# Kernel tuning notes

Hardware: AMD Instinct MI355X
Metric: run time of the kernel (lower is better)

The kernel has to match this reference:

```python
import functools
import jax, jax.numpy as jnp
from jax import lax
import numpy as np

D_MODEL = 1024
BATCH = 8
SEQ = 8192
DEPTH = 1
DEC_BATCH = 8
DEC_SEQ = 32
PAST_LEN = 4096

CHUNK = 64
H_A = 4
DK_A = 128
DV_A = 256
GATE_RANK = 16
GATE_TAU = 16.0
H_B = 8
HD_B = 64
BAND_CHUNKS = 8
REL_CLIP = 128
D_FF = 2816
CONV_W = 3
PLE_DIM = 256
EPS = 1e-6

QK_A = H_A * DK_A
V_A = H_A * DV_A
W_B = H_B * HD_B
REACH = BAND_CHUNKS * CHUNK
IN_SIZES = (QK_A, QK_A, V_A, V_A, GATE_RANK, W_B, W_B, W_B, D_MODEL, D_MODEL)
N_IN = sum(IN_SIZES)


def rms_norm(x, g):
    xf = x.astype(jnp.float32)
    y = xf * lax.rsqrt(jnp.mean(xf * xf, axis=-1, keepdims=True) + EPS) * g.astype(jnp.float32)
    return y.astype(x.dtype)


def split_cols(z):
    idx = np.cumsum(IN_SIZES)[:-1].tolist()
    return jnp.split(z, idx, axis=-1)


def gla_branch(q, k, v, r, alr, w_a2, b_a2, g_gla, s0, block):
    B, T, _ = q.shape
    n = T // block
    f32 = jnp.float32
    log_a = jax.nn.log_sigmoid((alr @ w_a2 + b_a2).astype(f32)) / GATE_TAU

    def to_blocks(t, e):
        return t.astype(f32).reshape(B, n, block, H_A, e).transpose(1, 0, 3, 2, 4)

    qb = to_blocks(q, DK_A) * DK_A ** -0.5
    kb = to_blocks(k, DK_A)
    vb = to_blocks(v, DV_A)
    ab = to_blocks(log_a, DK_A)
    mask = jnp.tril(jnp.ones((block, block), dtype=bool))[:, :, None]

    def step(S, inp):
        qi, ki, vi, ai = inp
        b = jnp.cumsum(ai, axis=2)
        decay = jnp.exp(jnp.where(mask, b[:, :, :, None, :] - b[:, :, None, :, :], -jnp.inf))
        scores = jnp.einsum('bhic,bhjc,bhijc->bhij', qi, ki, decay)
        o = (jnp.einsum('bhij,bhjv->bhiv', scores, vi)
             + jnp.einsum('bhic,bhcv->bhiv', qi * jnp.exp(b), S))
        bl = b[:, :, -1]
        S = (jnp.exp(bl)[..., None] * S
             + jnp.einsum('bhjc,bhjv->bhcv', ki * jnp.exp(bl[:, :, None] - b), vi))
        return S, o

    s_fin, o = lax.scan(step, s0.astype(f32), (qb, kb, vb, ab))
    o = o.transpose(1, 0, 3, 2, 4).reshape(B, T, H_A, DV_A)
    o = o * lax.rsqrt(jnp.mean(o * o, axis=-1, keepdims=True) + EPS)
    o = o.reshape(B, T, V_A) * g_gla.astype(f32)
    o = o.astype(q.dtype) * jax.nn.silu(r)
    return o, s_fin.astype(s0.dtype)


def band_attend(q, k, v, q_pos, k_pos, rel_bias):
    s = jnp.einsum('bqhe,bkhe->bhqk', q, k).astype(jnp.float32) * HD_B ** -0.5
    rel = jnp.clip(q_pos[:, None] - k_pos[None, :], -REL_CLIP, REL_CLIP) + REL_CLIP
    bias = rel_bias.astype(jnp.float32)[:, rel]
    qc = q_pos // CHUNK
    kc = k_pos // CHUNK
    vis = ((k_pos[None, :] >= 0) & (kc[None, :] <= qc[:, None])
           & (kc[None, :] >= qc[:, None] - BAND_CHUNKS))
    s = jnp.where(vis, s + bias, -jnp.inf)
    p = jax.nn.softmax(s, axis=-1)
    return jnp.einsum('bhqk,bkhe->bqhe', p.astype(v.dtype), v)


def attn_prompt(q, k, v, rel_bias):
    B, T, _ = q.shape
    qh = q.reshape(B, T, H_B, HD_B)
    kh = k.reshape(B, T, H_B, HD_B)
    vh = v.reshape(B, T, H_B, HD_B)
    pad = ((0, 0), (REACH, 0), (0, 0), (0, 0))
    kp = jnp.pad(kh, pad)
    vp = jnp.pad(vh, pad)

    def one_chunk(c):
        start = c * CHUNK
        qc = lax.dynamic_slice_in_dim(qh, start, CHUNK, axis=1)
        kc = lax.dynamic_slice_in_dim(kp, start, REACH + CHUNK, axis=1)
        vc = lax.dynamic_slice_in_dim(vp, start, REACH + CHUNK, axis=1)
        q_pos = start + jnp.arange(CHUNK, dtype=jnp.int32)
        k_pos = start - REACH + jnp.arange(REACH + CHUNK, dtype=jnp.int32)
        return band_attend(qc, kc, vc, q_pos, k_pos, rel_bias)

    o = lax.map(one_chunk, jnp.arange(T // CHUNK, dtype=jnp.int32))
    o = o.transpose(1, 0, 2, 3, 4).reshape(B, T, W_B)
    keep = min(REACH, T)
    return o, kh[:, T - keep:], vh[:, T - keep:]


def attn_sample(q, k, v, rel_bias, cache_k, cache_v):
    B, T, _ = q.shape
    qh = q.reshape(B, T, H_B, HD_B)
    kh = k.reshape(B, T, H_B, HD_B)
    vh = v.reshape(B, T, H_B, HD_B)
    lc = cache_k.shape[1]
    k_all = jnp.concatenate([cache_k.astype(kh.dtype), kh], axis=1)
    v_all = jnp.concatenate([cache_v.astype(vh.dtype), vh], axis=1)
    k_pos = jnp.concatenate([PAST_LEN - lc + jnp.arange(lc, dtype=jnp.int32),
                             PAST_LEN + jnp.arange(T, dtype=jnp.int32)])
    q_pos = PAST_LEN + jnp.arange(T, dtype=jnp.int32)
    o = band_attend(qh, k_all, v_all, q_pos, k_pos, rel_bias)
    return o.reshape(B, T, W_B), kh, vh


def conv_ffn(h, conv_s0, w_up, conv_w, conv_b, w_down):
    T = h.shape[1]
    a, g = jnp.split(h @ w_up, [D_FF], axis=-1)
    gx = jnp.concatenate([conv_s0.astype(g.dtype), g], axis=1)
    gc = conv_b + sum(conv_w[i] * gx[:, i:i + T] for i in range(CONV_W))
    y = (jax.nn.gelu(gc) * a) @ w_down
    return y, gx[:, T:]


def layer_forward(x, pe, attn_fn, gla_s0, gla_block, conv_s0, w):
    (g_pre_mix, w_in, w_a2, b_a2, g_gla, rel_bias, w_br_a, w_br_b, w_out, g_post_mix,
     g_pre_ffn, w_up, conv_w, conv_b, w_down, g_post_ffn,
     g_pre_ple, w_ple_gate, w_ple, g_post_ple) = w
    h = rms_norm(x, g_pre_mix)
    qa, ka, va, ra, alr, qb, kb, vb, ga, gb = split_cols(h @ w_in)
    oa, s_gla = gla_branch(qa, ka, va, ra, alr, w_a2, b_a2, g_gla, gla_s0, gla_block)
    ob, k_rows, v_rows = attn_fn(qb, kb, vb, rel_bias)
    mix = (jax.nn.sigmoid(ga) * (oa @ w_br_a) + jax.nn.sigmoid(gb) * (ob @ w_br_b)) @ w_out
    x = x + rms_norm(mix, g_post_mix)
    f, conv_new = conv_ffn(rms_norm(x, g_pre_ffn), conv_s0, w_up, conv_w, conv_b, w_down)
    x = x + rms_norm(f, g_post_ffn)
    gate = jax.nn.sigmoid(rms_norm(x, g_pre_ple) @ w_ple_gate)
    x = x + rms_norm(gate * (pe @ w_ple), g_post_ple)
    return x, k_rows, v_rows, s_gla, conv_new


def setup_inputs(seed: int = 0) -> dict:
    key = jax.random.key(seed)
    ks = iter(jax.random.split(key, 32))
    nrm = lambda shape, scale: scale * jax.random.normal(next(ks), shape, jnp.float32)
    gain = lambda shape: 1.0 + nrm(shape, 0.01)
    lc = min(REACH, PAST_LEN)
    return {
        'x_prompt': nrm((BATCH, SEQ, D_MODEL), 1.0),
        'x_sample': nrm((DEC_BATCH, DEC_SEQ, D_MODEL), 1.0),
        'cache_attn_k': nrm((DEPTH, DEC_BATCH, lc, H_B, HD_B), 1.0),
        'cache_attn_v': nrm((DEPTH, DEC_BATCH, lc, H_B, HD_B), 1.0),
        'state_gla': nrm((DEPTH, DEC_BATCH, H_A, DK_A, DV_A), 1.0),
        'state_conv': nrm((DEPTH, DEC_BATCH, CONV_W - 1, D_FF), 1.0),
        'p_prompt': nrm((DEPTH, BATCH, SEQ, PLE_DIM), 1.0),
        'p_sample': nrm((DEPTH, DEC_BATCH, DEC_SEQ, PLE_DIM), 1.0),
        'g_pre_mix': gain((DEPTH, D_MODEL)),
        'w_in': nrm((DEPTH, D_MODEL, N_IN), D_MODEL ** -0.5),
        'w_a2': nrm((DEPTH, GATE_RANK, QK_A), GATE_RANK ** -0.5),
        'b_a2': nrm((DEPTH, QK_A), 0.1),
        'g_gla': gain((DEPTH, V_A)),
        'rel_bias': nrm((DEPTH, H_B, 2 * REL_CLIP + 1), 0.1),
        'w_br_a': nrm((DEPTH, V_A, D_MODEL), V_A ** -0.5),
        'w_br_b': nrm((DEPTH, W_B, D_MODEL), W_B ** -0.5),
        'w_out': nrm((DEPTH, D_MODEL, D_MODEL), D_MODEL ** -0.5),
        'g_post_mix': gain((DEPTH, D_MODEL)),
        'g_pre_ffn': gain((DEPTH, D_MODEL)),
        'w_up': nrm((DEPTH, D_MODEL, 2 * D_FF), D_MODEL ** -0.5),
        'conv_w': nrm((DEPTH, CONV_W, D_FF), CONV_W ** -0.5),
        'conv_b': nrm((DEPTH, D_FF), 0.02),
        'w_down': nrm((DEPTH, D_FF, D_MODEL), D_FF ** -0.5),
        'g_post_ffn': gain((DEPTH, D_MODEL)),
        'g_pre_ple': gain((DEPTH, D_MODEL)),
        'w_ple_gate': nrm((DEPTH, D_MODEL, D_MODEL), D_MODEL ** -0.5),
        'w_ple': nrm((DEPTH, PLE_DIM, D_MODEL), PLE_DIM ** -0.5),
        'g_post_ple': gain((DEPTH, D_MODEL)),
    }


def reference(x_prompt, x_sample, cache_attn_k, cache_attn_v, state_gla, state_conv,
              p_prompt, p_sample, g_pre_mix, w_in, w_a2, b_a2, g_gla, rel_bias,
              w_br_a, w_br_b, w_out, g_post_mix, g_pre_ffn, w_up, conv_w, conv_b,
              w_down, g_post_ffn, g_pre_ple, w_ple_gate, w_ple, g_post_ple):
    bp = x_prompt.shape[0]
    ts = x_sample.shape[1]
    yp, ys = x_prompt, x_sample
    kp_l, vp_l, sp_l, cp_l, ks_l, vs_l, ss_l, cs_l = [], [], [], [], [], [], [], []
    for l in range(DEPTH):
        w = (g_pre_mix[l], w_in[l], w_a2[l], b_a2[l], g_gla[l], rel_bias[l], w_br_a[l],
             w_br_b[l], w_out[l], g_post_mix[l], g_pre_ffn[l], w_up[l], conv_w[l],
             conv_b[l], w_down[l], g_post_ffn[l], g_pre_ple[l], w_ple_gate[l], w_ple[l],
             g_post_ple[l])
        yp, kp, vp, sp, cp = layer_forward(
            yp, p_prompt[l], attn_prompt,
            jnp.zeros((bp, H_A, DK_A, DV_A), jnp.float32), CHUNK,
            jnp.zeros((bp, CONV_W - 1, D_FF), yp.dtype), w)
        ys, ks, vs, ss, cs = layer_forward(
            ys, p_sample[l],
            functools.partial(attn_sample, cache_k=cache_attn_k[l], cache_v=cache_attn_v[l]),
            state_gla[l], ts, state_conv[l], w)
        kp_l.append(kp); vp_l.append(vp); sp_l.append(sp); cp_l.append(cp)
        ks_l.append(ks); vs_l.append(vs); ss_l.append(ss); cs_l.append(cs)
    return (yp, ys,
            jnp.stack(kp_l), jnp.stack(vp_l), jnp.stack(sp_l), jnp.stack(cp_l),
            jnp.stack(ks_l), jnp.stack(vs_l), jnp.stack(ss_l), jnp.stack(cs_l))
```

## Files before the change

kernel.hip:

```cpp
#include <hip/hip_runtime.h>
#include <hip/hip_cooperative_groups.h>
#include <cstdio>
#include <cstdint>
namespace cg = cooperative_groups;

#define LAS __attribute__((address_space(3)))
typedef unsigned short bf16_t;
typedef short bf16x8 __attribute__((ext_vector_type(8)));
typedef float f32x4 __attribute__((ext_vector_type(4)));
typedef float f32x2 __attribute__((ext_vector_type(2)));
typedef unsigned u32x4 __attribute__((ext_vector_type(4)));
typedef unsigned u32x2 __attribute__((ext_vector_type(2)));
typedef __bf16 bf16x2_t __attribute__((ext_vector_type(2)));

constexpr int DM = 1024, TP = 65536, TSMP = 256, TT = TP + TSMP, SEQ = 8192;
constexpr int DFF = 2816;
constexpr int ZP = 6656;
constexpr int ZQA = 0, ZKA = 512, ZVA = 1024, ZRA = 2048, ZQB = 3072, ZKB = 3584, ZVB = 4096, ZGA = 4608, ZGB = 5632;
constexpr float EPS = 1e-6f;
constexpr float LOG2E = 1.4426950408889634f;
constexpr size_t O_YP = 0, O_YS = 67108864, O_KP = 67371008, O_VP = 69468160, O_SP = 71565312, O_CP = 72613888,
                 O_KS = 72658944, O_VS = 72790016, O_SS = 72921088, O_CS = 73969664;
constexpr size_t MiB = 1u << 20;
constexpr size_t WS_WIN = 0, WS_WBRA = 14 * MiB, WS_WBRB = 16 * MiB, WS_WOUT = 17 * MiB, WS_WUP = 19 * MiB, WS_WDN = 30 * MiB,
                 WS_WPG = 36 * MiB, WS_WPLE = 38 * MiB;
constexpr size_t WS_Z = 40 * MiB;
constexpr size_t WS_B2 = 876 * MiB;
constexpr size_t WS_SSQ = 1005 * MiB;
constexpr size_t WS_CTL = 1010 * MiB;
constexpr size_t WS_NEED = 1011 * MiB;
constexpr size_t WS_B3 = WS_Z;
constexpr size_t WS_ACT = WS_Z + 130 * MiB;
constexpr size_t WS_PB = WS_Z + 490 * MiB;
constexpr size_t WS_E = WS_Z + 530 * MiB;
constexpr size_t YO_B1 = 0;
constexpr size_t YO_PS = 130 * MiB;
constexpr size_t YO_DL = 164 * MiB;
constexpr size_t YO_ALR = 168 * MiB;

__device__ __forceinline__ float bf2f(bf16_t b) { return __uint_as_float(((unsigned)b) << 16); }
__device__ __forceinline__ unsigned pk2(float lo, float hi) { f32x2 v = {lo, hi}; bf16x2_t b = __builtin_convertvector(v, bf16x2_t); return __builtin_bit_cast(unsigned, b); }
__device__ __forceinline__ float lo2f(unsigned u) { return __uint_as_float(u << 16); }
__device__ __forceinline__ float hi2f(unsigned u) { return __uint_as_float(u & 0xffff0000u); }
__device__ __forceinline__ float fsigmoid(float x) { return __builtin_amdgcn_rcpf(1.0f + __builtin_amdgcn_exp2f(-x * LOG2E)); }
__device__ __forceinline__ float wave_sum(float v) {
#pragma unroll
    for (int o = 1; o < 64; o <<= 1) v += __shfl_xor(v, o);
    return v;
}
#define LDS_WAIT() asm volatile("s_waitcnt lgkmcnt(0)" ::: "memory")
#define BLOCK_SYNC() __syncthreads()

namespace pg8 {
// ... 255 lines not shown
                        const int t = trow0 + r;
                        if (r >= 2 && t < SEQ) {
                            *(u32x2*)(ACT + (size_t)(bq * SEQ + t) * DFF + ch0 + 4 * n) = w;
                            if (t >= SEQ - 2) *(f32x4*)(out + O_CP + (size_t)(bq * 2 + (t - (SEQ - 2))) * DFF + ch0 + 4 * n) = acc[ai][1][m][n];
                        }
                    }
                    asm volatile("" ::: "memory");
                }
        }
        asm volatile("s_waitcnt lgkmcnt(0)" ::: "memory"); __builtin_amdgcn_s_barrier(); asm volatile("" ::: "memory");
    }
};
#undef PG8_BAR
}

constexpr int NWAVES = 8, NTHR = 512;
constexpr int RING_BYTES = 131072, XB_OFF = RING_BYTES, LDS_BYTES = 147456;

struct Args {
    const float* in[28]; float* out; unsigned char* ws; int ph_lo, ph_hi;
};
struct Frame {
    LAS unsigned char* lds; int tid, lane, wave, vcu, G;
};
__device__ __forceinline__ void fresh(Frame& F) { int t = threadIdx.x; asm volatile("" : "+v"(t)); F.tid = t; F.lane = t & 63; F.wave = __builtin_amdgcn_readfirstlane(t >> 6); }

__device__ __forceinline__ void transpose_item(const float* W, int ldw, int K, bf16_t* WT, int k0, int c_src, int r_dst, int nvalid, LAS float* scr, int lane) {
#pragma unroll 8
    for (int i = 0; i < 32; ++i) { const int kk = 2 * i + (lane >> 5); const int c = lane & 31; scr[kk * 33 + c] = (c < nvalid) ? W[(size_t)(k0 + kk) * ldw + c_src + c] : 0.f; }
    LDS_WAIT(); asm volatile("" ::: "memory");
// ... 88 lines not shown

__device__ __forceinline__ void gla_prepass_item(const Args& a, Frame& F, int item) {
    const int n = item & 127, h = (item >> 7) & 3, b = item >> 9;
    const size_t row0 = (size_t)b * SEQ + 64 * n;
    bf16_t* Z = (bf16_t*)(a.ws + WS_Z);
    const float* alr = (const float*)((unsigned char*)a.out + YO_ALR);
    bf16_t* PS = (bf16_t*)((unsigned char*)a.out + YO_PS) + (size_t)item * 4096;
    float* DL = (float*)((unsigned char*)a.out + YO_DL) + (size_t)item * 128;
    LAS float* AL = (LAS float*)(F.lds);
    LAS float* WA = (LAS float*)(F.lds + 4096);
    LAS float* BA = (LAS float*)(F.lds + 12288);
    LAS float* GS = (LAS float*)(F.lds + 12800);
    LAS bf16_t* QL = (LAS bf16_t*)(F.lds + 16384);
    LAS bf16_t* KL = (LAS bf16_t*)(F.lds + 16384 + 17408);
    LAS bf16_t* VL = (LAS bf16_t*)(F.lds + 16384 + 2 * 17408);
    const int tid = F.tid;
    if (tid < 256) *(LAS f32x4*)(AL + tid * 4) = *(const f32x4*)(alr + row0 * 16 + tid * 4);
    { const int r = tid >> 5, c4 = (tid & 31) * 4; *(LAS f32x4*)(WA + r * 128 + c4) = *(const f32x4*)(a.in[10] + (size_t)r * 512 + h * 128 + c4); }
    if (tid < 128) BA[tid] = a.in[11][h * 128 + tid];
#pragma unroll
    for (int i = 0; i < 4; ++i) { const int c = tid + 512 * i; const int t = c >> 5, d8 = (c & 31) * 8;
        *(LAS u32x4*)(VL + t * 264 + d8) = *(const u32x4*)(Z + (row0 + t) * ZP + ZVA + h * 256 + d8); }
    BLOCK_SYNC();
    const int c = tid & 127, tg = tid >> 7;
    float cs[16];
    {
        float wv[16];
#pragma unroll
        for (int r = 0; r < 16; ++r) wv[r] = WA[r * 128 + c];
        const float bb = BA[c];
        float run = 0.f;
#pragma unroll
        for (int i = 0; i < 16; ++i) {
            const int t = tg * 16 + i; float d = bb;
#pragma unroll
            for (int r4 = 0; r4 < 4; ++r4) { const f32x4 av = *(const LAS f32x4*)(AL + t * 16 + r4 * 4); d += av.x * wv[r4 * 4] + av.y * wv[r4 * 4 + 1] + av.z * wv[r4 * 4 + 2] + av.w * wv[r4 * 4 + 3]; }
            run += log_sigmoid(d) * (1.0f / 16.0f); cs[i] = run;
        }
        GS[tg * 128 + c] = run;
    }
    BLOCK_SYNC();
    {
        float off = 0.f;
#pragma unroll
        for (int g2 = 0; g2 < 3; ++g2) if (g2 < tg) off += GS[g2 * 128 + c];
#pragma unroll
        for (int i = 0; i < 16; ++i) {
            const int t = tg * 16 + i; const float bcum = cs[i] + off;
            const float eb = __builtin_amdgcn_exp2f(bcum * LOG2E), enb = __builtin_amdgcn_exp2f(-bcum * LOG2E);
            const float q = bf2f(Z[(row0 + t) * ZP + ZQA + h * 128 + c]), k = bf2f(Z[(row0 + t) * ZP + ZKA + h * 128 + c]);
            QL[t * 136 + c] = (bf16_t)(pk2(q * eb, 0.f) & 0xffffu); KL[t * 136 + c] = (bf16_t)(pk2(k * enb, 0.f) & 0xffffu);
            if (t == 63) DL[c] = eb;
        }
    }
    BLOCK_SYNC();
    {
        const int lr = F.lane & 15, g = F.lane >> 4, mt = F.wave >> 1;
#pragma unroll
        for (int jj = 0; jj < 2; ++jj) {
            const int jt = 2 * (F.wave & 1) + jj;
            f32x4 s = {0.f, 0.f, 0.f, 0.f};
#pragma unroll
            for (int ks = 0; ks < 4; ++ks) {
                const bf16x8 kf = *(const LAS bf16x8*)(KL + (16 * jt + lr) * 136 + 32 * ks + 8 * g);
                const bf16x8 qf = *(const LAS bf16x8*)(QL + (16 * mt + lr) * 136 + 32 * ks + 8 * g);
// ... 15 lines not shown
        unsigned e[8];
#pragma unroll
        for (int q = 0; q < 8; ++q) e[q] = KL[(8 * t8 + q) * 136 + ch];
        u32x4 w; w.x = e[0] | (e[1] << 16); w.y = e[2] | (e[3] << 16); w.z = e[4] | (e[5] << 16); w.w = e[6] | (e[7] << 16);
        *(u32x4*)(Z + (row0 + (ch >> 1)) * ZP + ZKA + h * 128 + (ch & 1) * 64 + 8 * t8) = w; }
#pragma unroll
    for (int i = 0; i < 4; ++i) { const int cc = tid + 512 * i; const int dv = cc >> 3, t8 = cc & 7;
        unsigned e[8];
#pragma unroll
        for (int q = 0; q < 8; ++q) e[q] = VL[(8 * t8 + q) * 264 + dv];
        u32x4 w; w.x = e[0] | (e[1] << 16); w.y = e[2] | (e[3] << 16); w.z = e[4] | (e[5] << 16); w.w = e[6] | (e[7] << 16);
        *(u32x4*)(Z + (row0 + (dv >> 2)) * ZP + ZVA + h * 256 + (dv & 3) * 64 + 8 * t8) = w; }
    BLOCK_SYNC();
}

__device__ __forceinline__ void gla_chain(const Args& a, Frame& F, int b, int h) {
    bf16_t* Z = (bf16_t*)(a.ws + WS_Z);
    const bf16_t* PSg = (const bf16_t*)((unsigned char*)a.out + YO_PS);
    const float* DLg = (const float*)((unsigned char*)a.out + YO_DL);
    constexpr int BUFB = 45056;
    LAS float* XS = (LAS float*)(F.lds + 2 * BUFB);
    LAS float* DLs = (LAS float*)(F.lds + 2 * BUFB + 4096);
    const int tid = F.tid, lane = F.lane, w = F.wave, lr = lane & 15, g = lane >> 4;
    const float* ggla = a.in[12] + h * 256;
    float gg[2]; gg[0] = ggla[32 * w + lr]; gg[1] = ggla[32 * w + 16 + lr];
    f32x4 S[8][2];
#pragma unroll
    for (int mt = 0; mt < 8; ++mt) { S[mt][0] = (f32x4){0.f, 0.f, 0.f, 0.f}; S[mt][1] = (f32x4){0.f, 0.f, 0.f, 0.f}; }
    u32x4 sq[2], sk[2], sp; f32x4 sd = {0.f, 0.f, 0.f, 0.f}; bf16x8 Vn[2][2], Vf[2][2];
#define GC_LOAD(nn) do { const size_t r0_ = (size_t)b * SEQ + 64 * (nn); const int item_ = (b * 4 + h) * 128 + (nn); \
        _Pragma("unroll") for (int i_ = 0; i_ < 2; ++i_) { const int c_ = tid + 512 * i_; \
            sq[i_] = *(const u32x4*)(Z + (r0_ + (c_ >> 4)) * ZP + ZQA + h * 128 + 8 * (c_ & 15)); \
            const int ch_ = c_ >> 3; sk[i_] = *(const u32x4*)(Z + (r0_ + (ch_ >> 1)) * ZP + ZKA + h * 128 + (ch_ & 1) * 64 + 8 * (c_ & 7)); } \
        sp = *(const u32x4*)(PSg + (size_t)item_ * 4096 + (tid >> 3) * 64 + 8 * (tid & 7)); \
        if (tid < 32) sd = *(const f32x4*)(DLg + (size_t)item_ * 128 + 4 * tid); \
        _Pragma("unroll") for (int nt_ = 0; nt_ < 2; ++nt_) _Pragma("unroll") for (int ks_ = 0; ks_ < 2; ++ks_) { const int dv_ = 32 * w + 16 * nt_ + lr; \
            Vn[nt_][ks_] = *(const bf16x8*)(Z + (r0_ + (dv_ >> 2)) * ZP + ZVA + h * 256 + (dv_ & 3) * 64 + 32 * ks_ + 8 * g); } } while (0)
#define GC_STORE(bufi) do { LAS unsigned char* B_ = F.lds + (bufi) * BUFB; \
        _Pragma("unroll") for (int i_ = 0; i_ < 2; ++i_) { const int c_ = tid + 512 * i_; \
            *(LAS u32x4*)(B_ + ((c_ >> 4) * 136 + 8 * (c_ & 15)) * 2) = sq[i_]; \
            *(LAS u32x4*)(B_ + 17408 + ((c_ >> 3) * 72 + 8 * (c_ & 7)) * 2) = sk[i_]; } \
        *(LAS u32x4*)(B_ + 17408 + 18432 + ((tid >> 3) * 72 + 8 * (tid & 7)) * 2) = sp; \
        if (tid < 32) *(LAS f32x4*)(DLs + (bufi) * 128 + 4 * tid) = sd; } while (0)
    GC_LOAD(0); GC_STORE(0);
#pragma unroll
    for (int nt = 0; nt < 2; ++nt) { Vf[nt][0] = Vn[nt][0]; Vf[nt][1] = Vn[nt][1]; }
    BLOCK_SYNC();
    for (int n = 0; n < 128; ++n) {
        const int bi = n & 1;
        const size_t row0 = (size_t)b * SEQ + 64 * n;
        if (n + 1 < 128) GC_LOAD(n + 1);
        const LAS bf16_t* QL = (const LAS bf16_t*)(F.lds + bi * BUFB);
        const LAS bf16_t* KT = (const LAS bf16_t*)(F.lds + bi * BUFB + 17408);
        const LAS bf16_t* PL = (const LAS bf16_t*)(F.lds + bi * BUFB + 17408 + 18432);
        f32x4 o[4][2];
#pragma unroll
        for (int mt = 0; mt < 4; ++mt) { o[mt][0] = (f32x4){0.f, 0.f, 0.f, 0.f}; o[mt][1] = (f32x4){0.f, 0.f, 0.f, 0.f}; }
#pragma unroll
        for (int ks = 0; ks < 2; ++ks)
#pragma unroll
            for (int mt = 0; mt < 4; ++mt) {
                const bf16x8 pf = *(const LAS bf16x8*)(PL + (16 * mt + lr) * 72 + 32 * ks + 8 * g);
                o[mt][0] = __builtin_amdgcn_mfma_f32_16x16x32_bf16(pf, Vf[0][ks], o[mt][0], 0, 0, 0);
                o[mt][1] = __builtin_amdgcn_mfma_f32_16x16x32_bf16(pf, Vf[1][ks], o[mt][1], 0, 0, 0);
            }
        if (n + 1 < 128) GC_STORE(bi ^ 1);
#pragma unroll
        for (int s = 0; s < 4; ++s) {
            bf16x8 sb[2];
#pragma unroll
            for (int nt = 0; nt < 2; ++nt) { u32x4 t; t.x = pk2(S[2 * s][nt][0], S[2 * s][nt][1]); t.y = pk2(S[2 * s][nt][2], S[2 * s][nt][3]); t.z = pk2(S[2 * s + 1][nt][0], S[2 * s + 1][nt][1]); t.w = pk2(S[2 * s + 1][nt][2], S[2 * s + 1][nt][3]); sb[nt] = __builtin_bit_cast(bf16x8, t); }
#pragma unroll
            for (int mt = 0; mt < 4; ++mt) {
                const bf16x8 qf = *(const LAS bf16x8*)(QL + (16 * mt + lr) * 136 + 32 * s + 8 * g);
                o[mt][0] = __builtin_amdgcn_mfma_f32_16x16x32_bf16(qf, sb[0], o[mt][0], 0, 0, 0);
                o[mt][1] = __builtin_amdgcn_mfma_f32_16x16x32_bf16(qf, sb[1], o[mt][1], 0, 0, 0);
            }
        }
#pragma unroll
        for (int mt = 0; mt < 8; ++mt) {
#pragma unroll
            for (int ks = 0; ks < 2; ++ks) {
                const bf16x8 kf = *(const LAS bf16x8*)(KT + (16 * mt + lr) * 72 + 32 * ks + 8 * g);
                S[mt][0] = __builtin_amdgcn_mfma_f32_16x16x32_bf16(kf, Vf[0][ks], S[mt][0], 0, 0, 0);
                S[mt][1] = __builtin_amdgcn_mfma_f32_16x16x32_bf16(kf, Vf[1][ks], S[mt][1], 0, 0, 0);
            }
            const f32x4 dd = *(const LAS f32x4*)(DLs + bi * 128 + 16 * mt + 4 * g);
            S[mt][0] = S[mt][0] * dd; S[mt][1] = S[mt][1] * dd;
        }
#pragma unroll
        for (int mt = 0; mt < 4; ++mt)
#pragma unroll
            for (int i = 0; i < 4; ++i) {
                float p = o[mt][0][i] * o[mt][0][i] + o[mt][1][i] * o[mt][1][i];
                p += __shfl_xor(p, 1); p += __shfl_xor(p, 2); p += __shfl_xor(p, 4); p += __shfl_xor(p, 8);
                if (lr == 0) XS[(bi * 64 + 16 * mt + 4 * g + i) * 8 + w] = p;
            }
        BLOCK_SYNC();
#pragma unroll
        for (int mt = 0; mt < 4; ++mt)
#pragma unroll
            for (int i = 0; i < 4; ++i) {
                const int tok = 16 * mt + 4 * g + i;
                const f32x4 x0 = *(const LAS f32x4*)(XS + (bi * 64 + tok) * 8), x1 = *(const LAS f32x4*)(XS + (bi * 64 + tok) * 8 + 4);
                const float tot = ((x0.x + x0.y) + (x0.z + x0.w)) + ((x1.x + x1.y) + (x1.z + x1.w));
                const float rstd = 1.0f / sqrtf(tot * (1.0f / 256.0f) + EPS);
#pragma unroll
                for (int nt = 0; nt < 2; ++nt) {
                    bf16_t* rp = Z + (row0 + tok) * ZP + ZRA + h * 256 + 32 * w + 16 * nt + lr;
                    const float r = bf2f(*rp);
                    const float v = o[mt][nt][i] * rstd * gg[nt] * (r * fsigmoid(r));
                    *rp = (bf16_t)(pk2(v, 0.f) & 0xffffu);
                }
            }
#pragma unroll
        for (int nt = 0; nt < 2; ++nt) { Vf[nt][0] = Vn[nt][0]; Vf[nt][1] = Vn[nt][1]; }
    }
#undef GC_LOAD
#undef GC_STORE
    float* so = a.out + O_SP + (size_t)(b * 4 + h) * 128 * 256;
    int lr2 = lr, g2 = g; asm volatile("" : "+v"(lr2), "+v"(g2));
#pragma unroll
    for (int mt = 0; mt < 8; ++mt)
#pragma unroll
        for (int nt = 0; nt < 2; ++nt)
#pragma unroll
            for (int i = 0; i < 4; ++i) so[(size_t)(16 * mt + 4 * g2 + i) * 256 + 32 * w + 16 * nt + lr2] = S[mt][nt][i];
    BLOCK_SYNC();
}

__device__ __forceinline__ void gla_sample_item(const Args& a, Frame& F, int bs, int h) {
    bf16_t* Z = (bf16_t*)(a.ws + WS_Z);
    const float* alr = (const float*)((unsigned char*)a.out + YO_ALR);
    const size_t row0 = (size_t)TP + 32 * bs;
    LAS float* GA = (LAS float*)(F.lds);
    LAS float* KL = (LAS float*)(F.lds + 16384);
    LAS float* QL = (LAS float*)(F.lds + 32768);
    LAS float* OL = (LAS float*)(F.lds + 49152);
    const int tid = F.tid;
    {
        const int c = tid & 127, tg = tid >> 7;
        float wv[16];
#pragma unroll
// ... 208 lines not shown
    F.lds = (LAS unsigned char*)lds_raw;
    F.tid = threadIdx.x; F.lane = F.tid & 63; F.wave = __builtin_amdgcn_readfirstlane(F.tid >> 6);
    F.G = gridDim.x; { const int bx = blockIdx.x; F.vcu = (F.G % 8 == 0) ? (bx % 8) * (F.G / 8) + bx / 8 : bx; }
    unsigned char* ws = a.ws; unsigned char* yo = (unsigned char*)a.out;
    bf16_t* Z = (bf16_t*)(ws + WS_Z);
    bf16_t* B1 = (bf16_t*)(yo + YO_B1); bf16_t* B2 = (bf16_t*)(ws + WS_B2); bf16_t* B3 = (bf16_t*)(ws + WS_B3);
    float* SSQ = (float*)(ws + WS_SSQ);
    const int lo = a.ph_lo, hi = a.ph_hi;
#define IN(k) (lo <= (k) && (k) < hi)
#define SEAM(k) do { if (IN(k) && IN((k) + 1)) { if ((k) == 0) grid.sync(); else grid_bar((unsigned*)(ws + WS_CTL) + 64 * (k), (unsigned)F.G); } } while (0)
    pg8::StaticOrder S;

    fresh(F);
    if (IN(0)) p0_prologue(a, F);
    SEAM(0);
    if (IN(1)) {
        pg8::Gemm g{B1, (const bf16_t*)(ws + WS_WIN), DM, DM, 0}; S.init(257, 27, F.G, (int)blockIdx.x);
        pg8::EpiZ E{Z, (float*)(yo + YO_ALR), a.out};
        pg8::gemm_phase(F.lds, g, S, E);
    }
    SEAM(1);
    fresh(F);
    if (IN(2)) { for (int it = F.vcu; it < 4096; it += F.G) gla_prepass_item(a, F, it); }
    SEAM(2);
    fresh(F);
    if (IN(3)) {
        if (F.vcu < 32) gla_chain(a, F, F.vcu >> 2, F.vcu & 3);
        else {
            const int ab = F.vcu - 32, NA = F.G - 32;
            if (ab < 32) gla_sample_item(a, F, ab >> 2, ab & 3);
            for (int u = ab; u < 64 + 2048; u += NA) {
                if (u < 64) attn_unit(a, F, 1, u >> 3, u & 7, 0);
                else { const int v = u - 64; attn_unit(a, F, 0, v >> 8, (v >> 5) & 7, v & 31); }
            }
        }
    }
    SEAM(3);
    if (IN(4)) {
        { pg8::Gemm g{Z + ZRA, (const bf16_t*)(ws + WS_WBRA), ZP, 1024, 0}; S.init(257, 4, F.G, (int)blockIdx.x);
          pg8::EpiEw<1> E{B1, DM, Z + ZGA, ZP, nullptr, 0, nullptr}; pg8::gemm_phase(F.lds, g, S, E); }
        { pg8::Gemm g{Z + ZQB, (const bf16_t*)(ws + WS_WBRB), ZP, 512, 0}; S.init(257, 4, F.G, (int)blockIdx.x);
          pg8::EpiEw<2> E{B1, DM, Z + ZGB, ZP, B1, DM, nullptr}; pg8::gemm_phase(F.lds, g, S, E); }
    }
    SEAM(4);
    if (IN(5)) {
        pg8::Gemm g{B1, (const bf16_t*)(ws + WS_WOUT), DM, 1024, 0}; S.init(257, 4, F.G, (int)blockIdx.x);
        pg8::EpiEw<3> E{B2, DM, nullptr, 0, nullptr, 0, SSQ}; pg8::gemm_phase(F.lds, g, S, E);
    }
    SEAM(5);
    fresh(F);
    if (IN(6)) row_pass<true, false>(a, F, true, B2, SSQ, a.in[17], a.in[18], B3, nullptr);
    SEAM(6);
    if (IN(7)) {
        pg8::Gemm g{B3, (const bf16_t*)(ws + WS_WUP), DM, 1024, 1}; S.init(265, 22, F.G, (int)blockIdx.x);
        pg8::EpiConv E{(bf16_t*)(ws + WS_ACT), a.in[20], a.in[21], a.in[5], a.out, (LAS float*)(F.lds + XB_OFF)};
        pg8::gemm_phase(F.lds, g, S, E);
    }
    SEAM(7);
    if (IN(8)) {
        pg8::Gemm g{(const bf16_t*)(ws + WS_ACT), (const bf16_t*)(ws + WS_WDN), DFF, DFF, 0}; S.init(257, 4, F.G, (int)blockIdx.x);
        pg8::EpiEw<3> E{B2, DM, nullptr, 0, nullptr, 0, SSQ}; pg8::gemm_phase(F.lds, g, S, E);
    }
    SEAM(8);
    fresh(F);
    if (IN(9)) row_pass<true, true>(a, F, false, B2, SSQ, a.in[23], a.in[24], B3, (bf16_t*)(ws + WS_PB));
    SEAM(9);
    if (IN(10)) {
        { pg8::Gemm g{(const bf16_t*)(ws + WS_PB), (const bf16_t*)(ws + WS_WPLE), 256, 256, 0}; S.init(257, 4, F.G, (int)blockIdx.x);
          pg8::EpiEw<0> E{(bf16_t*)(ws + WS_E), DM, nullptr, 0, nullptr, 0, nullptr}; pg8::gemm_phase(F.lds, g, S, E); }
        { pg8::Gemm g{B3, (const bf16_t*)(ws + WS_WPG), DM, 1024, 0}; S.init(257, 4, F.G, (int)blockIdx.x);
          pg8::EpiEw<4> E{B2, DM, (const bf16_t*)(ws + WS_E), DM, nullptr, 0, SSQ}; pg8::gemm_phase(F.lds, g, S, E); }
    }
    SEAM(10);
    fresh(F);
    if (IN(11)) row_pass<false, false>(a, F, false, B2, SSQ, a.in[27], nullptr, nullptr, nullptr);
#undef IN
#undef SEAM
}

extern "C" void kernel_launch(void* const* d_in, const int* in_sizes, int n_in, void* d_out, int out_size, void* d_ws, size_t ws_size, hipStream_t stream) {
    static int grid = 0;
    if (grid == 0) {
        if (n_in != 28 || ws_size < WS_NEED || out_size != 74014720) { fprintf(stderr, "kernel_launch: unexpected n_in %d / ws %zu / out %d\n", n_in, ws_size, out_size); grid = -1; return; }
        int dev = 0, cus = 0, per_cu = 0;
        hipGetDevice(&dev); hipDeviceGetAttribute(&cus, hipDeviceAttributeMultiprocessorCount, dev);
        if (hipFuncSetAttribute((const void*)fwd_megakernel, hipFuncAttributeMaxDynamicSharedMemorySize, LDS_BYTES) != hipSuccess) { fprintf(stderr, "kernel_launch: hipFuncSetAttribute failed\n"); grid = -1; return; }
        if (hipOccupancyMaxActiveBlocksPerMultiprocessor(&per_cu, (const void*)fwd_megakernel, NTHR, LDS_BYTES) != hipSuccess || per_cu < 1) { fprintf(stderr, "kernel_launch: occupancy query gives %d\n", per_cu); per_cu = 1; }
        (void)hipGetLastError();
        grid = cus;
        if (grid % 8 != 0 || grid < 64) { fprintf(stderr, "kernel_launch: unexpected CU count %d\n", cus); }
    }
    if (grid < 0) return;
    if (hipMemsetAsync((char*)d_ws + WS_CTL, 0, 4096, stream) != hipSuccess) { fprintf(stderr, "kernel_launch: memset failed\n"); return; }
    Args a{};
    for (int i = 0; i < 28; ++i) a.in[i] = (const float*)d_in[i];
    a.out = (float*)d_out; a.ws = (unsigned char*)d_ws; a.ph_lo = 0; a.ph_hi = 12;
    void* args[] = {&a};
    hipError_t e = hipLaunchCooperativeKernel((const void*)fwd_megakernel, dim3(grid), dim3(NTHR), args, LDS_BYTES, stream);
    if (e != hipSuccess) fprintf(stderr, "cooperative launch failed: %s (grid %d)\n", hipGetErrorString(e), grid);
}
```

Measured before the change: 4.942 ms.

## Split GLA chain across two CUs per head and defer normalization to a new phase

The sequential GLA recurrence is split over two workgroups per (batch, head), each owning half of the value dimension. This doubles the CUs running the serial chain from 32 to 64 and halves per-CU MFMA work. Chunk Q/K/P tiles are now loaded straight into swizzled LDS via global_load_lds double buffering. The per-head rmsnorm and silu(r) gating move to a new grid-wide gla_finish phase that reads raw outputs and partial sums of squares from scratch memory. This adds an extra phase barrier and extra global traffic, leaves fewer CUs for attention units, and adds probe repeat macros (default 1) around two phases.

Measured after the change: 4.153 ms. -16.0%, faster.

```diff
diff --git a/kernel.hip b/kernel.hip
--- a/kernel.hip
+++ b/kernel.hip
@@ -37,6 +37,7 @@
 constexpr size_t YO_PS = 130 * MiB;
 constexpr size_t YO_DL = 164 * MiB;
 constexpr size_t YO_ALR = 168 * MiB;
+constexpr size_t YO_SQP = 176 * MiB;
 
 __device__ __forceinline__ float bf2f(bf16_t b) { return __uint_as_float(((unsigned)b) << 16); }
 __device__ __forceinline__ unsigned pk2(float lo, float hi) { f32x2 v = {lo, hi}; bf16x2_t b = __builtin_convertvector(v, bf16x2_t); return __builtin_bit_cast(unsigned, b); }
@@ -322,6 +323,12 @@
 #undef PG8_BAR
 }
 
+#ifndef PROBE_REP1
+#define PROBE_REP1 1
+#endif
+#ifndef PROBE_REP7
+#define PROBE_REP7 1
+#endif
 constexpr int NWAVES = 8, NTHR = 512;
 constexpr int RING_BYTES = 131072, XB_OFF = RING_BYTES, LDS_BYTES = 147456;
 
@@ -440,6 +447,8 @@
     LAS bf16_t* QL = (LAS bf16_t*)(F.lds + 16384);
     LAS bf16_t* KL = (LAS bf16_t*)(F.lds + 16384 + 17408);
     LAS bf16_t* VL = (LAS bf16_t*)(F.lds + 16384 + 2 * 17408);
+    LAS bf16_t* QR = (LAS bf16_t*)(F.lds + 16384 + 2 * 17408 + 33792);
+    LAS bf16_t* KR = (LAS bf16_t*)(F.lds + 16384 + 3 * 17408 + 33792);
     const int tid = F.tid;
     if (tid < 256) *(LAS f32x4*)(AL + tid * 4) = *(const f32x4*)(alr + row0 * 16 + tid * 4);
     { const int r = tid >> 5, c4 = (tid & 31) * 4; *(LAS f32x4*)(WA + r * 128 + c4) = *(const f32x4*)(a.in[10] + (size_t)r * 512 + h * 128 + c4); }
@@ -447,6 +456,10 @@
 #pragma unroll
     for (int i = 0; i < 4; ++i) { const int c = tid + 512 * i; const int t = c >> 5, d8 = (c & 31) * 8;
         *(LAS u32x4*)(VL + t * 264 + d8) = *(const u32x4*)(Z + (row0 + t) * ZP + ZVA + h * 256 + d8); }
+#pragma unroll
+    for (int i = 0; i < 2; ++i) { const int cc = tid + 512 * i; const int t = cc >> 4, c8 = (cc & 15) * 8;
+        *(LAS u32x4*)(QR + t * 136 + c8) = *(const u32x4*)(Z + (row0 + t) * ZP + ZQA + h * 128 + c8);
+        *(LAS u32x4*)(KR + t * 136 + c8) = *(const u32x4*)(Z + (row0 + t) * ZP + ZKA + h * 128 + c8); }
     BLOCK_SYNC();
     const int c = tid & 127, tg = tid >> 7;
     float cs[16];
@@ -474,7 +487,7 @@
         for (int i = 0; i < 16; ++i) {
             const int t = tg * 16 + i; const float bcum = cs[i] + off;
             const float eb = __builtin_amdgcn_exp2f(bcum * LOG2E), enb = __builtin_amdgcn_exp2f(-bcum * LOG2E);
-            const float q = bf2f(Z[(row0 + t) * ZP + ZQA + h * 128 + c]), k = bf2f(Z[(row0 + t) * ZP + ZKA + h * 128 + c]);
+            const float q = bf2f(QR[t * 136 + c]), k = bf2f(KR[t * 136 + c]);
             QL[t * 136 + c] = (bf16_t)(pk2(q * eb, 0.f) & 0xffffu); KL[t * 136 + c] = (bf16_t)(pk2(k * enb, 0.f) & 0xffffu);
             if (t == 63) DL[c] = eb;
         }
@@ -520,119 +533,137 @@
     BLOCK_SYNC();
 }
 
-__device__ __forceinline__ void gla_chain(const Args& a, Frame& F, int b, int h) {
-    bf16_t* Z = (bf16_t*)(a.ws + WS_Z);
+__device__ __forceinline__ float dpp_sum16(float v) {
+    v += __builtin_bit_cast(float, __builtin_amdgcn_update_dpp(0, __builtin_bit_cast(int, v), 0xB1, 0xf, 0xf, false));
+    v += __builtin_bit_cast(float, __builtin_amdgcn_update_dpp(0, __builtin_bit_cast(int, v), 0x4E, 0xf, 0xf, false));
+    v += __builtin_bit_cast(float, __builtin_amdgcn_update_dpp(0, __builtin_bit_cast(int, v), 0x141, 0xf, 0xf, false));
+    v += __builtin_bit_cast(float, __builtin_amdgcn_update_dpp(0, __builtin_bit_cast(int, v), 0x128, 0xf, 0xf, false));
+    return v;
+}
+__device__ __forceinline__ void gla_chain(const Args& a, Frame& F, int b, int h, int half) {
+    const bf16_t* Z = (const bf16_t*)(a.ws + WS_Z);
+    bf16_t* ORAW = (bf16_t*)(a.ws + WS_B2);
+    float* SQP = (float*)((unsigned char*)a.out + YO_SQP);
     const bf16_t* PSg = (const bf16_t*)((unsigned char*)a.out + YO_PS);
     const float* DLg = (const float*)((unsigned char*)a.out + YO_DL);
-    constexpr int BUFB = 45056;
-    LAS float* XS = (LAS float*)(F.lds + 2 * BUFB);
-    LAS float* DLs = (LAS float*)(F.lds + 2 * BUFB + 4096);
+    constexpr int BUFB = 40960;
+    LAS float* DLs = (LAS float*)(F.lds + 2 * BUFB);
     const int tid = F.tid, lane = F.lane, w = F.wave, lr = lane & 15, g = lane >> 4;
-    const float* ggla = a.in[12] + h * 256;
-    float gg[2]; gg[0] = ggla[32 * w + lr]; gg[1] = ggla[32 * w + 16 + lr];
-    f32x4 S[8][2];
-#pragma unroll
-    for (int mt = 0; mt < 8; ++mt) { S[mt][0] = (f32x4){0.f, 0.f, 0.f, 0.f}; S[mt][1] = (f32x4){0.f, 0.f, 0.f, 0.f}; }
-    u32x4 sq[2], sk[2], sp; f32x4 sd = {0.f, 0.f, 0.f, 0.f}; bf16x8 Vn[2][2], Vf[2][2];
-#define GC_LOAD(nn) do { const size_t r0_ = (size_t)b * SEQ + 64 * (nn); const int item_ = (b * 4 + h) * 128 + (nn); \
-        _Pragma("unroll") for (int i_ = 0; i_ < 2; ++i_) { const int c_ = tid + 512 * i_; \
-            sq[i_] = *(const u32x4*)(Z + (r0_ + (c_ >> 4)) * ZP + ZQA + h * 128 + 8 * (c_ & 15)); \
-            const int ch_ = c_ >> 3; sk[i_] = *(const u32x4*)(Z + (r0_ + (ch_ >> 1)) * ZP + ZKA + h * 128 + (ch_ & 1) * 64 + 8 * (c_ & 7)); } \
-        sp = *(const u32x4*)(PSg + (size_t)item_ * 4096 + (tid >> 3) * 64 + 8 * (tid & 7)); \
+    const int dv0 = 128 * half + 16 * w;
+    f32x4 S[8];
+#pragma unroll
+    for (int mt = 0; mt < 8; ++mt) S[mt] = (f32x4){0.f, 0.f, 0.f, 0.f};
+    f32x4 sd = {0.f, 0.f, 0.f, 0.f}; bf16x8 Vn[2], Vf[2];
+    size_t qsrc[2], ksrc[2]; int psrc;
+#pragma unroll
+    for (int i = 0; i < 2; ++i) {
+        const int q = 2 * w + i;
+        { const int r = 4 * q + (lane >> 4), p = (lane & 15) ^ (r & 15); qsrc[i] = (size_t)r * ZP + ZQA + h * 128 + 8 * p; }
+        { const int ch = 8 * q + (lane >> 3), p = (lane & 7) ^ (ch & 7); ksrc[i] = (size_t)(ch >> 1) * ZP + ZKA + h * 128 + (ch & 1) * 64 + 8 * p; }
+    }
+    { const int i = 8 * w + (lane >> 3), p = (lane & 7) ^ (i & 7); psrc = i * 64 + 8 * p; }
+#define GC_DMA(nn, bufi) do { const size_t r0_ = (size_t)b * SEQ + 64 * (nn); const int item_ = (b * 4 + h) * 128 + (nn); LAS unsigned char* B_ = F.lds + (bufi) * BUFB; \
+        _Pragma("unroll") for (int i_ = 0; i_ < 2; ++i_) { \
+            __builtin_amdgcn_global_load_lds((const unsigned*)(Z + r0_ * ZP + qsrc[i_]), (LAS unsigned*)(B_ + (2 * w + i_) * 1024), 16, 0, 0); \
+            __builtin_amdgcn_global_load_lds((const unsigned*)(Z + r0_ * ZP + ksrc[i_]), (LAS unsigned*)(B_ + 16384 + (2 * w + i_) * 1024), 16, 0, 0); } \
+        __builtin_amdgcn_global_load_lds((const unsigned*)(PSg + (size_t)item_ * 4096 + psrc), (LAS unsigned*)(B_ + 32768 + w * 1024), 16, 0, 0); \
         if (tid < 32) sd = *(const f32x4*)(DLg + (size_t)item_ * 128 + 4 * tid); \
-        _Pragma("unroll") for (int nt_ = 0; nt_ < 2; ++nt_) _Pragma("unroll") for (int ks_ = 0; ks_ < 2; ++ks_) { const int dv_ = 32 * w + 16 * nt_ + lr; \
-            Vn[nt_][ks_] = *(const bf16x8*)(Z + (r0_ + (dv_ >> 2)) * ZP + ZVA + h * 256 + (dv_ & 3) * 64 + 32 * ks_ + 8 * g); } } while (0)
-#define GC_STORE(bufi) do { LAS unsigned char* B_ = F.lds + (bufi) * BUFB; \
-        _Pragma("unroll") for (int i_ = 0; i_ < 2; ++i_) { const int c_ = tid + 512 * i_; \
-            *(LAS u32x4*)(B_ + ((c_ >> 4) * 136 + 8 * (c_ & 15)) * 2) = sq[i_]; \
-            *(LAS u32x4*)(B_ + 17408 + ((c_ >> 3) * 72 + 8 * (c_ & 7)) * 2) = sk[i_]; } \
-        *(LAS u32x4*)(B_ + 17408 + 18432 + ((tid >> 3) * 72 + 8 * (tid & 7)) * 2) = sp; \
-        if (tid < 32) *(LAS f32x4*)(DLs + (bufi) * 128 + 4 * tid) = sd; } while (0)
-    GC_LOAD(0); GC_STORE(0);
-#pragma unroll
-    for (int nt = 0; nt < 2; ++nt) { Vf[nt][0] = Vn[nt][0]; Vf[nt][1] = Vn[nt][1]; }
+        _Pragma("unroll") for (int ks_ = 0; ks_ < 2; ++ks_) { const int dv_ = dv0 + lr; \
+            Vn[ks_] = *(const bf16x8*)(Z + (r0_ + (dv_ >> 2)) * ZP + ZVA + h * 256 + (dv_ & 3) * 64 + 32 * ks_ + 8 * g); } } while (0)
+    GC_DMA(0, 0);
+    if (tid < 32) *(LAS f32x4*)(DLs + 4 * tid) = sd;
+    Vf[0] = Vn[0]; Vf[1] = Vn[1];
+    asm volatile("s_waitcnt vmcnt(0)" ::: "memory");
     BLOCK_SYNC();
     for (int n = 0; n < 128; ++n) {
         const int bi = n & 1;
         const size_t row0 = (size_t)b * SEQ + 64 * n;
-        if (n + 1 < 128) GC_LOAD(n + 1);
-        const LAS bf16_t* QL = (const LAS bf16_t*)(F.lds + bi * BUFB);
-        const LAS bf16_t* KT = (const LAS bf16_t*)(F.lds + bi * BUFB + 17408);
-        const LAS bf16_t* PL = (const LAS bf16_t*)(F.lds + bi * BUFB + 17408 + 18432);
-        f32x4 o[4][2];
-#pragma unroll
-        for (int mt = 0; mt < 4; ++mt) { o[mt][0] = (f32x4){0.f, 0.f, 0.f, 0.f}; o[mt][1] = (f32x4){0.f, 0.f, 0.f, 0.f}; }
+        if (n + 1 < 128) GC_DMA(n + 1, bi ^ 1);
+        const LAS unsigned char* QL = F.lds + bi * BUFB;
+        const LAS unsigned char* KT = F.lds + bi * BUFB + 16384;
+        const LAS unsigned char* PL = F.lds + bi * BUFB + 32768;
+        f32x4 o[4];
+#pragma unroll
+        for (int mt = 0; mt < 4; ++mt) o[mt] = (f32x4){0.f, 0.f, 0.f, 0.f};
 #pragma unroll
         for (int ks = 0; ks < 2; ++ks)
 #pragma unroll
             for (int mt = 0; mt < 4; ++mt) {
-                const bf16x8 pf = *(const LAS bf16x8*)(PL + (16 * mt + lr) * 72 + 32 * ks + 8 * g);
-                o[mt][0] = __builtin_amdgcn_mfma_f32_16x16x32_bf16(pf, Vf[0][ks], o[mt][0], 0, 0, 0);
-                o[mt][1] = __builtin_amdgcn_mfma_f32_16x16x32_bf16(pf, Vf[1][ks], o[mt][1], 0, 0, 0);
-            }
-        if (n + 1 < 128) GC_STORE(bi ^ 1);
+                const bf16x8 pf = *(const LAS bf16x8*)(PL + (16 * mt + lr) * 128 + (((4 * ks + g) ^ (lr & 7)) << 4));
+                o[mt] = __builtin_amdgcn_mfma_f32_16x16x32_bf16(pf, Vf[ks], o[mt], 0, 0, 0);
+            }
 #pragma unroll
         for (int s = 0; s < 4; ++s) {
-            bf16x8 sb[2];
-#pragma unroll
-            for (int nt = 0; nt < 2; ++nt) { u32x4 t; t.x = pk2(S[2 * s][nt][0], S[2 * s][nt][1]); t.y = pk2(S[2 * s][nt][2], S[2 * s][nt][3]); t.z = pk2(S[2 * s + 1][nt][0], S[2 * s + 1][nt][1]); t.w = pk2(S[2 * s + 1][nt][2], S[2 * s + 1][nt][3]); sb[nt] = __builtin_bit_cast(bf16x8, t); }
+            u32x4 t; t.x = pk2(S[2 * s][0], S[2 * s][1]); t.y = pk2(S[2 * s][2], S[2 * s][3]); t.z = pk2(S[2 * s + 1][0], S[2 * s + 1][1]); t.w = pk2(S[2 * s + 1][2], S[2 * s + 1][3]);
+            const bf16x8 sb = __builtin_bit_cast(bf16x8, t);
 #pragma unroll
             for (int mt = 0; mt < 4; ++mt) {
-                const bf16x8 qf = *(const LAS bf16x8*)(QL + (16 * mt + lr) * 136 + 32 * s + 8 * g);
-                o[mt][0] = __builtin_amdgcn_mfma_f32_16x16x32_bf16(qf, sb[0], o[mt][0], 0, 0, 0);
-                o[mt][1] = __builtin_amdgcn_mfma_f32_16x16x32_bf16(qf, sb[1], o[mt][1], 0, 0, 0);
+                const bf16x8 qf = *(const LAS bf16x8*)(QL + (16 * mt + lr) * 256 + (((4 * s + g) ^ lr) << 4));
+                o[mt] = __builtin_amdgcn_mfma_f32_16x16x32_bf16(qf, sb, o[mt], 0, 0, 0);
             }
         }
 #pragma unroll
         for (int mt = 0; mt < 8; ++mt) {
 #pragma unroll
             for (int ks = 0; ks < 2; ++ks) {
-                const bf16x8 kf = *(const LAS bf16x8*)(KT + (16 * mt + lr) * 72 + 32 * ks + 8 * g);
-                S[mt][0] = __builtin_amdgcn_mfma_f32_16x16x32_bf16(kf, Vf[0][ks], S[mt][0], 0, 0, 0);
-                S[mt][1] = __builtin_amdgcn_mfma_f32_16x16x32_bf16(kf, Vf[1][ks], S[mt][1], 0, 0, 0);
+                const bf16x8 kf = *(const LAS bf16x8*)(KT + (16 * mt + lr) * 128 + (((4 * ks + g) ^ (lr & 7)) << 4));
+                S[mt] = __builtin_amdgcn_mfma_f32_16x16x32_bf16(kf, Vf[ks], S[mt], 0, 0, 0);
             }
             const f32x4 dd = *(const LAS f32x4*)(DLs + bi * 128 + 16 * mt + 4 * g);
-            S[mt][0] = S[mt][0] * dd; S[mt][1] = S[mt][1] * dd;
+            S[mt] = S[mt] * dd;
         }
 #pragma unroll
         for (int mt = 0; mt < 4; ++mt)
 #pragma unroll
             for (int i = 0; i < 4; ++i) {
-                float p = o[mt][0][i] * o[mt][0][i] + o[mt][1][i] * o[mt][1][i];
-                p += __shfl_xor(p, 1); p += __shfl_xor(p, 2); p += __shfl_xor(p, 4); p += __shfl_xor(p, 8);
-                if (lr == 0) XS[(bi * 64 + 16 * mt + 4 * g + i) * 8 + w] = p;
-            }
+                const size_t row = row0 + 16 * mt + 4 * g + i;
+                ORAW[row * DM + h * 256 + dv0 + lr] = (bf16_t)(pk2(o[mt][i], 0.f) & 0xffffu);
+                const float p = dpp_sum16(o[mt][i] * o[mt][i]);
+                if (lr == 0) SQP[(row * 4 + h) * 16 + half * 8 + w] = p;
+            }
+        if (tid < 32) *(LAS f32x4*)(DLs + (bi ^ 1) * 128 + 4 * tid) = sd;
+        Vf[0] = Vn[0]; Vf[1] = Vn[1];
+        asm volatile("s_waitcnt vmcnt(0)" ::: "memory");
         BLOCK_SYNC();
-#pragma unroll
-        for (int mt = 0; mt < 4; ++mt)
-#pragma unroll
-            for (int i = 0; i < 4; ++i) {
-                const int tok = 16 * mt + 4 * g + i;
-                const f32x4 x0 = *(const LAS f32x4*)(XS + (bi * 64 + tok) * 8), x1 = *(const LAS f32x4*)(XS + (bi * 64 + tok) * 8 + 4);
-                const float tot = ((x0.x + x0.y) + (x0.z + x0.w)) + ((x1.x + x1.y) + (x1.z + x1.w));
-                const float rstd = 1.0f / sqrtf(tot * (1.0f / 256.0f) + EPS);
-#pragma unroll
-                for (int nt = 0; nt < 2; ++nt) {
-                    bf16_t* rp = Z + (row0 + tok) * ZP + ZRA + h * 256 + 32 * w + 16 * nt + lr;
-                    const float r = bf2f(*rp);
-                    const float v = o[mt][nt][i] * rstd * gg[nt] * (r * fsigmoid(r));
-                    *rp = (bf16_t)(pk2(v, 0.f) & 0xffffu);
-                }
-            }
-#pragma unroll
-        for (int nt = 0; nt < 2; ++nt) { Vf[nt][0] = Vn[nt][0]; Vf[nt][1] = Vn[nt][1]; }
-    }
-#undef GC_LOAD
-#undef GC_STORE
+    }
+#undef GC_DMA
     float* so = a.out + O_SP + (size_t)(b * 4 + h) * 128 * 256;
     int lr2 = lr, g2 = g; asm volatile("" : "+v"(lr2), "+v"(g2));
 #pragma unroll
     for (int mt = 0; mt < 8; ++mt)
 #pragma unroll
-        for (int nt = 0; nt < 2; ++nt)
-#pragma unroll
-            for (int i = 0; i < 4; ++i) so[(size_t)(16 * mt + 4 * g2 + i) * 256 + 32 * w + 16 * nt + lr2] = S[mt][nt][i];
+        for (int i = 0; i < 4; ++i) so[(size_t)(16 * mt + 4 * g2 + i) * 256 + dv0 + lr2] = S[mt][i];
     BLOCK_SYNC();
+}
+
+__device__ __forceinline__ void gla_finish(const Args& a, Frame& F) {
+    bf16_t* Z = (bf16_t*)(a.ws + WS_Z);
+    const bf16_t* ORAW = (const bf16_t*)(a.ws + WS_B2);
+    const float* SQP = (const float*)((unsigned char*)a.out + YO_SQP);
+    const int gw = F.vcu * NWAVES + F.wave, NGW = F.G * NWAVES, lane = F.lane, hd = lane >> 4;
+    f32x4 gg[4];
+#pragma unroll
+    for (int j = 0; j < 4; ++j) gg[j] = *(const f32x4*)(a.in[12] + 16 * lane + 4 * j);
+    for (int m = gw; m < TP; m += NGW) {
+        const f32x4* sp = (const f32x4*)(SQP + ((size_t)m * 4 + hd) * 16);
+        const f32x4 s0 = sp[0], s1 = sp[1], s2 = sp[2], s3 = sp[3];
+        const u32x4 oa0 = *(const u32x4*)(ORAW + (size_t)m * DM + 16 * lane), oa1 = *(const u32x4*)(ORAW + (size_t)m * DM + 16 * lane + 8);
+        u32x4* rp = (u32x4*)(Z + (size_t)m * ZP + ZRA + 16 * lane);
+        const u32x4 r0 = rp[0], r1 = rp[1];
+        const float tot = ((s0.x + s0.y) + (s0.z + s0.w)) + ((s1.x + s1.y) + (s1.z + s1.w)) + ((s2.x + s2.y) + (s2.z + s2.w)) + ((s3.x + s3.y) + (s3.z + s3.w));
+        const float rstd = 1.0f / sqrtf(tot * (1.0f / 256.0f) + EPS);
+        const unsigned ow[8] = {oa0.x, oa0.y, oa0.z, oa0.w, oa1.x, oa1.y, oa1.z, oa1.w};
+        const unsigned rw[8] = {r0.x, r0.y, r0.z, r0.w, r1.x, r1.y, r1.z, r1.w};
+        unsigned res[8];
+#pragma unroll
+        for (int q = 0; q < 8; ++q) {
+            const float ra = lo2f(rw[q]), rb = hi2f(rw[q]);
+            const float va = lo2f(ow[q]) * rstd * gg[q >> 1][(q & 1) * 2] * (ra * fsigmoid(ra));
+            const float vb = hi2f(ow[q]) * rstd * gg[q >> 1][(q & 1) * 2 + 1] * (rb * fsigmoid(rb));
+            res[q] = pk2(va, vb);
+        }
+        rp[0] = (u32x4){res[0], res[1], res[2], res[3]}; rp[1] = (u32x4){res[4], res[5], res[6], res[7]};
+    }
 }
 
 __device__ __forceinline__ void gla_sample_item(const Args& a, Frame& F, int bs, int h) {
@@ -871,6 +902,7 @@
     fresh(F);
     if (IN(0)) p0_prologue(a, F);
     SEAM(0);
+    for (int rep_ = 0; rep_ < PROBE_REP1; ++rep_)
     if (IN(1)) {
         pg8::Gemm g{B1, (const bf16_t*)(ws + WS_WIN), DM, DM, 0}; S.init(257, 27, F.G, (int)blockIdx.x);
         pg8::EpiZ E{Z, (float*)(yo + YO_ALR), a.out};
@@ -882,9 +914,9 @@
     SEAM(2);
     fresh(F);
     if (IN(3)) {
-        if (F.vcu < 32) gla_chain(a, F, F.vcu >> 2, F.vcu & 3);
+        if (F.vcu < 64) gla_chain(a, F, F.vcu >> 3, (F.vcu >> 1) & 3, F.vcu & 1);
         else {
-            const int ab = F.vcu - 32, NA = F.G - 32;
+            const int ab = F.vcu - 64, NA = F.G - 64;
             if (ab < 32) gla_sample_item(a, F, ab >> 2, ab & 3);
             for (int u = ab; u < 64 + 2048; u += NA) {
                 if (u < 64) attn_unit(a, F, 1, u >> 3, u & 7, 0);
@@ -893,44 +925,48 @@
         }
     }
     SEAM(3);
-    if (IN(4)) {
+    fresh(F);
+    if (IN(4)) gla_finish(a, F);
+    SEAM(4);
+    if (IN(5)) {
         { pg8::Gemm g{Z + ZRA, (const bf16_t*)(ws + WS_WBRA), ZP, 1024, 0}; S.init(257, 4, F.G, (int)blockIdx.x);
           pg8::EpiEw<1> E{B1, DM, Z + ZGA, ZP, nullptr, 0, nullptr}; pg8::gemm_phase(F.lds, g, S, E); }
         { pg8::Gemm g{Z + ZQB, (const bf16_t*)(ws + WS_WBRB), ZP, 512, 0}; S.init(257, 4, F.G, (int)blockIdx.x);
           pg8::EpiEw<2> E{B1, DM, Z + ZGB, ZP, B1, DM, nullptr}; pg8::gemm_phase(F.lds, g, S, E); }
     }
-    SEAM(4);
-    if (IN(5)) {
+    SEAM(5);
+    if (IN(6)) {
         pg8::Gemm g{B1, (const bf16_t*)(ws + WS_WOUT), DM, 1024, 0}; S.init(257, 4, F.G, (int)blockIdx.x);
         pg8::EpiEw<3> E{B2, DM, nullptr, 0, nullptr, 0, SSQ}; pg8::gemm_phase(F.lds, g, S, E);
     }
-    SEAM(5);
+    SEAM(6);
     fresh(F);
-    if (IN(6)) row_pass<true, false>(a, F, true, B2, SSQ, a.in[17], a.in[18], B3, nullptr);
-    SEAM(6);
-    if (IN(7)) {
+    if (IN(7)) row_pass<true, false>(a, F, true, B2, SSQ, a.in[17], a.in[18], B3, nullptr);
+    SEAM(7);
+    for (int rep_ = 0; rep_ < PROBE_REP7; ++rep_)
+    if (IN(8)) {
         pg8::Gemm g{B3, (const bf16_t*)(ws + WS_WUP), DM, 1024, 1}; S.init(265, 22, F.G, (int)blockIdx.x);
         pg8::EpiConv E{(bf16_t*)(ws + WS_ACT), a.in[20], a.in[21], a.in[5], a.out, (LAS float*)(F.lds + XB_OFF)};
         pg8::gemm_phase(F.lds, g, S, E);
     }
-    SEAM(7);
-    if (IN(8)) {
+    SEAM(8);
+    if (IN(9)) {
         pg8::Gemm g{(const bf16_t*)(ws + WS_ACT), (const bf16_t*)(ws + WS_WDN), DFF, DFF, 0}; S.init(257, 4, F.G, (int)blockIdx.x);
         pg8::EpiEw<3> E{B2, DM, nullptr, 0, nullptr, 0, SSQ}; pg8::gemm_phase(F.lds, g, S, E);
     }
-    SEAM(8);
+    SEAM(9);
     fresh(F);
-    if (IN(9)) row_pass<true, true>(a, F, false, B2, SSQ, a.in[23], a.in[24], B3, (bf16_t*)(ws + WS_PB));
-    SEAM(9);
-    if (IN(10)) {
+    if (IN(10)) row_pass<true, true>(a, F, false, B2, SSQ, a.in[23], a.in[24], B3, (bf16_t*)(ws + WS_PB));
+    SEAM(10);
+    if (IN(11)) {
         { pg8::Gemm g{(const bf16_t*)(ws + WS_PB), (const bf16_t*)(ws + WS_WPLE), 256, 256, 0}; S.init(257, 4, F.G, (int)blockIdx.x);
           pg8::EpiEw<0> E{(bf16_t*)(ws + WS_E), DM, nullptr, 0, nullptr, 0, nullptr}; pg8::gemm_phase(F.lds, g, S, E); }
         { pg8::Gemm g{B3, (const bf16_t*)(ws + WS_WPG), DM, 1024, 0}; S.init(257, 4, F.G, (int)blockIdx.x);
           pg8::EpiEw<4> E{B2, DM, (const bf16_t*)(ws + WS_E), DM, nullptr, 0, SSQ}; pg8::gemm_phase(F.lds, g, S, E); }
     }
-    SEAM(10);
+    SEAM(11);
     fresh(F);
-    if (IN(11)) row_pass<false, false>(a, F, false, B2, SSQ, a.in[27], nullptr, nullptr, nullptr);
+    if (IN(12)) row_pass<false, false>(a, F, false, B2, SSQ, a.in[27], nullptr, nullptr, nullptr);
 #undef IN
 #undef SEAM
 }
@@ -951,7 +987,7 @@
     if (hipMemsetAsync((char*)d_ws + WS_CTL, 0, 4096, stream) != hipSuccess) { fprintf(stderr, "kernel_launch: memset failed\n"); return; }
     Args a{};
     for (int i = 0; i < 28; ++i) a.in[i] = (const float*)d_in[i];
-    a.out = (float*)d_out; a.ws = (unsigned char*)d_ws; a.ph_lo = 0; a.ph_hi = 12;
+    a.out = (float*)d_out; a.ws = (unsigned char*)d_ws; a.ph_lo = 0; a.ph_hi = 13;
     void* args[] = {&a};
     hipError_t e = hipLaunchCooperativeKernel((const void*)fwd_megakernel, dim3(grid), dim3(NTHR), args, LDS_BYTES, stream);
     if (e != hipSuccess) fprintf(stderr, "cooperative launch failed: %s (grid %d)\n", hipGetErrorString(e), grid);
```
